# Optimization experiments

Hardware: AMD Instinct MI355X
Metric: run time of the kernel (lower is better)

Reference implementation:

```python
import math
import jax, jax.numpy as jnp
from jax import lax

D_MODEL = 1024
BATCH = 8
SEQ = 4096
DEPTH = 2

GRID_W = 64
CTX_LEN = 256
N_MOD = 6
EPS = 1e-6
ATTN_WIDTH = D_MODEL // 2
LRU_WIDTH = D_MODEL // 4
SGU_WIDTH = D_MODEL - ATTN_WIDTH - LRU_WIDTH
ATTN_HEADS = 4
ATTN_V_DIM = ATTN_WIDTH // ATTN_HEADS
ATTN_QK_DIM = ATTN_V_DIM // 2
ROPE_AXIS_DIM = ATTN_QK_DIM // 2
ROPE_THETA = 10000.0
Q_BLOCK = 128
LRU_HEADS = 4
LRU_BLOCK = LRU_WIDTH // LRU_HEADS
CONV_WIDTH = 4
CONV_PAD_L = 1
LRU_C = 8.0
SGU_GROUPS = 4
SGU_GROUP_DIM = SGU_WIDTH // SGU_GROUPS
CHUNK = 128
FFN_HIDDEN = -(-8 * D_MODEL // (3 * 256)) * 256
Q0 = 0
K0 = ATTN_WIDTH
V0 = 2 * ATTN_WIDTH
LX0 = 3 * ATTN_WIDTH
LG0 = LX0 + LRU_WIDTH
SU0 = LG0 + LRU_WIDTH
SV0 = SU0 + SGU_WIDTH
PROJ_WIDTH = SV0 + SGU_WIDTH


def rmsnorm(x, g):
    xf = x.astype(jnp.float32)
    y = xf * lax.rsqrt(jnp.mean(xf * xf, axis=-1, keepdims=True) + EPS)
    return (y * g).astype(x.dtype)


def modulate(h, shift, scale):
    return h * (1 + scale) + shift


def axial_rope_tables(t_len):
    rows = t_len // GRID_W
    row = jnp.repeat(jnp.arange(rows), GRID_W).astype(jnp.float32)
    col = jnp.tile(jnp.arange(GRID_W), rows).astype(jnp.float32)
    n = ROPE_AXIS_DIM // 2
    inv = ROPE_THETA ** (-jnp.arange(n, dtype=jnp.float32) / n)
    ang_r = row[:, None] * inv[None, :]
    ang_c = col[:, None] * inv[None, :]
    return (jnp.cos(ang_r), jnp.sin(ang_r), jnp.cos(ang_c), jnp.sin(ang_c))


def _rotate(x, cos, sin):
    n = x.shape[-1] // 2
    x1, x2 = x[..., :n], x[..., n:]
    cos = cos[None, :, None, :]
    sin = sin[None, :, None, :]
    return jnp.concatenate([x1 * cos - x2 * sin, x1 * sin + x2 * cos], axis=-1)


def apply_rope(x, tabs):
    cr, sr, cc, sc = tabs
    xr = _rotate(x[..., :ROPE_AXIS_DIM], cr, sr)
    xc = _rotate(x[..., ROPE_AXIS_DIM:], cc, sc)
    return jnp.concatenate([xr, xc], axis=-1).astype(x.dtype)


def diff_attention(q1, q2, k1, k2, v, lam):
    scale = ATTN_QK_DIM ** -0.5
    s1 = jnp.einsum('bqhd,bkhd->bhqk', q1, k1).astype(jnp.float32) * scale
    s2 = jnp.einsum('bqhd,bkhd->bhqk', q2, k2).astype(jnp.float32) * scale
    w = jax.nn.softmax(s1, axis=-1) - lam * jax.nn.softmax(s2, axis=-1)
    return jnp.einsum('bhqk,bkhe->bqhe', w.astype(v.dtype), v)


def attention_mixer(pl, pc, lam_q, lam_k, g_attn, lam_init, tabs, need_ctx):
    B, T = pl.shape[0], pl.shape[1]
    Tc = pc.shape[1]
    H2 = 2 * ATTN_HEADS
    ql = apply_rope(pl[..., Q0:K0].reshape(B, T, H2, ATTN_QK_DIM), tabs)
    kl = apply_rope(pl[..., K0:V0].reshape(B, T, H2, ATTN_QK_DIM), tabs)
    vl = pl[..., V0:LX0].reshape(B, T, ATTN_HEADS, ATTN_V_DIM)
    qc = pc[..., Q0:K0].reshape(B, Tc, H2, ATTN_QK_DIM)
    kc = pc[..., K0:V0].reshape(B, Tc, H2, ATTN_QK_DIM)
    vc = pc[..., V0:LX0].reshape(B, Tc, ATTN_HEADS, ATTN_V_DIM)
    lq = lam_q.astype(jnp.float32)
    lk = lam_k.astype(jnp.float32)
    lam = jnp.exp(jnp.sum(lq[0] * lk[0])) - jnp.exp(jnp.sum(lq[1] * lk[1])) + lam_init
    k1 = jnp.concatenate([kc[:, :, 0::2], kl[:, :, 0::2]], axis=1)
    k2 = jnp.concatenate([kc[:, :, 1::2], kl[:, :, 1::2]], axis=1)
    v = jnp.concatenate([vc, vl], axis=1)
    nb = T // Q_BLOCK
    qb = ql.reshape(B, nb, Q_BLOCK, H2, ATTN_QK_DIM).swapaxes(0, 1)
    ol = lax.map(lambda q: diff_attention(q[:, :, 0::2], q[:, :, 1::2], k1, k2, v, lam), qb)
    ol = ol.swapaxes(0, 1).reshape(B, T, ATTN_HEADS, ATTN_V_DIM)

    def post(o):
        o = rmsnorm(o, g_attn) * (1.0 - lam_init)
        return o.reshape(o.shape[0], o.shape[1], ATTN_WIDTH)

    yl = post(ol)
    yc = None
    if need_ctx:
        oc = diff_attention(qc[:, :, 0::2], qc[:, :, 1::2], kc[:, :, 0::2], kc[:, :, 1::2], vc, lam)
        yc = post(oc)
    return yl, yc


def short_conv(x, w, b):
    T = x.shape[1]
    xp = jnp.pad(x, ((0, 0), (CONV_PAD_L, CONV_WIDTH - 1 - CONV_PAD_L), (0, 0)))
    return sum(xp[:, k:k + T] * w[k] for k in range(CONV_WIDTH)) + b


def block_diag(x, w):
    B, T = x.shape[0], x.shape[1]
    xh = x.reshape(B, T, LRU_HEADS, LRU_BLOCK)
    return jnp.einsum('bthi,hij->bthj', xh, w).reshape(B, T, LRU_WIDTH)


def _combine(e1, e2):
    a1, b1 = e1
    a2, b2 = e2
    return a1 * a2, a2 * b1 + b2


def linear_scan(a, bt, h0, reverse):
    idx = -1 if reverse else 0
    bt = bt.at[:, idx].add(a[:, idx] * h0)
    _, h = lax.associative_scan(_combine, (a, bt), reverse=reverse, axis=1)
    return h


def rglru_direction(xc, w_a, b_a, w_x, b_x, lam, h0, reverse):
    xf = xc.astype(jnp.float32)
    r = jax.nn.sigmoid(block_diag(xf, w_a) + b_a)
    i = jax.nn.sigmoid(block_diag(xf, w_x) + b_x)
    log_a = -LRU_C * r * jax.nn.softplus(-lam)
    a = jnp.exp(log_a)
    bt = jnp.sqrt(jnp.maximum(-jnp.expm1(2.0 * log_a), 0.0)) * (i * xf)
    h = linear_scan(a, bt, h0, reverse)
    final = h[:, 0] if reverse else h[:, -1]
    return h, final


def rglru_mixer(pl, pc, conv_w, conv_b, w_a, b_a, w_x, b_x, lam, need_ctx):
    cl = short_conv(pl[..., LX0:LG0], conv_w, conv_b)
    cc = short_conv(pc[..., LX0:LG0], conv_w, conv_b)
    B = pl.shape[0]
    h0 = jnp.zeros((B, LRU_WIDTH), jnp.float32)
    hl_sum = 0
    hc_sum = 0
    for d, rev in enumerate((False, True)):
        h_c, s_c = rglru_direction(cc, w_a[d], b_a[d], w_x[d], b_x[d], lam[d], h0, rev)
        h_l, _ = rglru_direction(cl, w_a[d], b_a[d], w_x[d], b_x[d], lam[d], s_c, rev)
        hl_sum = hl_sum + h_l
        hc_sum = hc_sum + h_c
    yl = hl_sum.astype(pl.dtype) * jax.nn.gelu(pl[..., LG0:SU0])
    yc = hc_sum.astype(pc.dtype) * jax.nn.gelu(pc[..., LG0:SU0]) if need_ctx else None
    return yl, yc


def sgu_mixer(p, g, w_s, b_s):
    B, T = p.shape[0], p.shape[1]
    u = jax.nn.gelu(p[..., SU0:SV0])
    v = jax.nn.gelu(p[..., SV0:PROJ_WIDTH])
    vn = rmsnorm(v.reshape(B, T, SGU_GROUPS, SGU_GROUP_DIM), g.reshape(SGU_GROUPS, SGU_GROUP_DIM))
    vc = vn.reshape(B, T // CHUNK, CHUNK, SGU_GROUPS, SGU_GROUP_DIM)
    m = jnp.einsum('gpq,bnqgc->bnpgc', w_s, vc) + b_s.T[:, :, None]
    return u * m.reshape(B, T, SGU_WIDTH)


def swiglu(h, wg, wu, wd):
    return (jax.nn.silu(h @ wg) * (h @ wu)) @ wd


def setup_inputs(seed: int = 0) -> dict:
    key = jax.random.key(seed)
    ks = jax.random.split(key, 28)
    f32 = jnp.float32
    L = DEPTH

    def nrm(k, shape, s):
        return jax.random.normal(k, shape, f32) * s

    u = jax.random.uniform(ks[16], (L, 2, LRU_WIDTH), f32, 0.9, 0.999)
    sig = u ** (1.0 / LRU_C)
    lru_lambda = jnp.log(sig) - jnp.log1p(-sig)
    return {
        'x': nrm(ks[0], (BATCH, SEQ, D_MODEL), 1.0),
        'c': nrm(ks[1], (BATCH, D_MODEL), 1.0),
        'ctx': nrm(ks[2], (BATCH, CTX_LEN, D_MODEL), 1.0),
        'c_ctx': nrm(ks[3], (D_MODEL,), 1.0),
        'w_ada': nrm(ks[4], (L, D_MODEL, N_MOD * D_MODEL), 0.5 * D_MODEL ** -0.5),
        'b_ada': nrm(ks[5], (L, N_MOD * D_MODEL), 0.02),
        'g_norm1': 1.0 + nrm(ks[6], (L, D_MODEL), 0.02),
        'g_norm2': 1.0 + nrm(ks[7], (L, D_MODEL), 0.02),
        'w_in': nrm(ks[8], (L, D_MODEL, PROJ_WIDTH), D_MODEL ** -0.5),
        'lam_q': nrm(ks[9], (L, 2, ATTN_QK_DIM), 0.1),
        'lam_k': nrm(ks[10], (L, 2, ATTN_QK_DIM), 0.1),
        'g_attn': 1.0 + nrm(ks[11], (L, ATTN_V_DIM), 0.02),
        'conv_w': nrm(ks[12], (L, CONV_WIDTH, LRU_WIDTH), CONV_WIDTH ** -0.5),
        'conv_b': nrm(ks[13], (L, LRU_WIDTH), 0.02),
        'w_rg_a': nrm(ks[14], (L, 2, LRU_HEADS, LRU_BLOCK, LRU_BLOCK), LRU_BLOCK ** -0.5),
        'b_rg_a': nrm(ks[15], (L, 2, LRU_WIDTH), 0.02),
        'w_rg_x': nrm(ks[17], (L, 2, LRU_HEADS, LRU_BLOCK, LRU_BLOCK), LRU_BLOCK ** -0.5),
        'b_rg_x': nrm(ks[18], (L, 2, LRU_WIDTH), 0.02),
        'lru_lambda': lru_lambda,
        'g_sgu': 1.0 + nrm(ks[19], (L, SGU_WIDTH), 0.02),
        'w_spatial': nrm(ks[20], (L, SGU_GROUPS, CHUNK, CHUNK), CHUNK ** -0.5),
        'b_spatial': 1.0 + nrm(ks[21], (L, SGU_GROUPS, CHUNK), 0.02),
        'w_out': nrm(ks[22], (L, D_MODEL, D_MODEL), D_MODEL ** -0.5),
        'w_ffn_gate': nrm(ks[23], (L, D_MODEL, FFN_HIDDEN), D_MODEL ** -0.5),
        'w_ffn_up': nrm(ks[24], (L, D_MODEL, FFN_HIDDEN), D_MODEL ** -0.5),
        'w_ffn_down': nrm(ks[25], (L, FFN_HIDDEN, D_MODEL), FFN_HIDDEN ** -0.5),
        'g_final': 1.0 + nrm(ks[26], (D_MODEL,), 0.02),
    }


def reference(x, c, ctx, c_ctx, w_ada, b_ada, g_norm1, g_norm2, w_in, lam_q, lam_k, g_attn,
              conv_w, conv_b, w_rg_a, b_rg_a, w_rg_x, b_rg_x, lru_lambda, g_sgu, w_spatial,
              b_spatial, w_out, w_ffn_gate, w_ffn_up, w_ffn_down, g_final):
    S = x.shape[1]
    tabs = axial_rope_tables(S)
    xl, xc = x, ctx
    for l in range(DEPTH):
        last = l == DEPTH - 1
        lam_init = 0.8 - 0.6 * math.exp(-0.3 * l)
        mod_l = jnp.split((jax.nn.silu(c) @ w_ada[l] + b_ada[l])[:, None, :], N_MOD, axis=-1)
        mod_c = jnp.split(jax.nn.silu(c_ctx) @ w_ada[l] + b_ada[l], N_MOD, axis=-1)
        hl = modulate(rmsnorm(xl, g_norm1[l]), mod_l[0], mod_l[1])
        hc = modulate(rmsnorm(xc, g_norm1[l]), mod_c[0], mod_c[1])
        pl = hl @ w_in[l]
        pc = hc @ w_in[l]
        al, ac = attention_mixer(pl, pc, lam_q[l], lam_k[l], g_attn[l], lam_init, tabs, not last)
        rl, rc = rglru_mixer(pl, pc, conv_w[l], conv_b[l], w_rg_a[l], b_rg_a[l], w_rg_x[l],
                             b_rg_x[l], lru_lambda[l], not last)
        sl = sgu_mixer(pl, g_sgu[l], w_spatial[l], b_spatial[l])
        xl = xl + mod_l[2] * (jnp.concatenate([al, rl, sl], axis=-1) @ w_out[l])
        hl2 = modulate(rmsnorm(xl, g_norm2[l]), mod_l[3], mod_l[4])
        xl = xl + mod_l[5] * swiglu(hl2, w_ffn_gate[l], w_ffn_up[l], w_ffn_down[l])
        if not last:
            sc = sgu_mixer(pc, g_sgu[l], w_spatial[l], b_spatial[l])
            xc = xc + mod_c[2] * (jnp.concatenate([ac, rc, sc], axis=-1) @ w_out[l])
            hc2 = modulate(rmsnorm(xc, g_norm2[l]), mod_c[3], mod_c[4])
            xc = xc + mod_c[5] * swiglu(hc2, w_ffn_gate[l], w_ffn_up[l], w_ffn_down[l])
    return rmsnorm(xl, g_final)
```

## Files before the change

kernel.hip:

```cpp
#include <hip/hip_runtime.h>
#include <hip/hip_cooperative_groups.h>
#include <cstdio>
#include <cstdint>
namespace cg = cooperative_groups;

#ifndef MK_SINGLE
#define MK_SINGLE 1
#endif
#ifndef PH_MASK
#define PH_MASK 0xFFFF
#endif
#define EN(k) (((PH_MASK) >> (k)) & 1)
#ifndef PROBE_NDUP
#define PROBE_NDUP 0
#define PROBE_DUP0 0
#define PROBE_DUPSTEP 6
#endif
#ifndef ATT_VAR
#define ATT_VAR 0
#endif

constexpr int NB = 8, SEQ = 4096, CTXL = 256, TB = SEQ + CTXL, MROWS = NB * TB, DM = 1024, PW = 2560, FH = 2816, NF = 2 * FH, NLAYER = 2;
constexpr int Q0c = 0, K0c = 512, V0c = 1024, LX0 = 1536, LG0 = 1792, SU0 = 2048, SV0 = 2304;
constexpr int NMS = 9, NMOD = 6 * DM;
// ... 446 lines not shown
    if (hi == 0) li_l[r32] = l_reg; asm volatile("s_waitcnt lgkmcnt(0)" ::: "memory");
    if (map == 0) {
#pragma unroll
      for (int r = 0; r < 16; ++r) { const float rl = __builtin_amdgcn_rcpf(li_l[crow(r, hi)]);
        stash[(r * 2 + 0) * 64 + lane] = cvtpk(o[0][r] * rl, o[1][r] * rl); stash[(r * 2 + 1) * 64 + lane] = cvtpk(o[2][r] * rl, o[3][r] * rl); SBAR(); }
    } else if (ATT_VAR != 1) {
      char* Yc = (char*)Y; const unsigned yoff = ((q0 + wid * 32) * DM + h * 128 + r32) * 2u;
      float gv[4];
#pragma unroll
      for (int d0 = 0; d0 < 4; ++d0) gv[d0] = gattn[d0 * 32 + r32] * oscale;
      SBAR();
#pragma unroll
      for (int r = 0; r < 16; ++r) { const float rl = lam * __builtin_amdgcn_rcpf(li_l[crow(r, hi)]);
        const unsigned w0 = stash[(r * 2 + 0) * 64 + lane], w1 = stash[(r * 2 + 1) * 64 + lane];
        const float e0 = bflo(w0) - o[0][r] * rl, e1 = bfhi(w0) - o[1][r] * rl, e2 = bflo(w1) - o[2][r] * rl, e3 = bfhi(w1) - o[3][r] * rl;
        float ssq = (e0 * e0 + e1 * e1) + (e2 * e2 + e3 * e3);
        if (ATT_VAR != 3) { ssq += __shfl_xor(ssq, 1); ssq += __shfl_xor(ssq, 2); ssq += __shfl_xor(ssq, 4); ssq += __shfl_xor(ssq, 8); ssq += __shfl_xor(ssq, 16); }
        const float rs = rsqrtf(ssq * (1.f / 128.f) + 1e-6f);
        bf16_t* yr = (bf16_t*)(Yc + (yoff + (unsigned)crow(r, hi) * (DM * 2u)));
        if (ATT_VAR != 4) { yr[0] = f2bf(e0 * rs * gv[0]); yr[32] = f2bf(e1 * rs * gv[1]); yr[64] = f2bf(e2 * rs * gv[2]); yr[96] = f2bf(e3 * rs * gv[3]); } else { yr[0] = f2bf(e0 * rs + e1 + e2 + e3); } SBAR(); }
    }
    __syncthreads();
#undef SLOAD
#undef SWRITE
#undef SWAIT
#undef RESC
  }
}
#undef KSWZ
}
namespace lru {
using att::f32x16; using att::crow;
constexpr int RS = 528;
constexpr int OFF_CL = 0, OFF_YS = 128 * RS;
template <bool PASS2>
__device__ __forceinline__ void lru_unit(char* lds, const bf16_t* __restrict__ P, bf16_t* __restrict__ Y, int b, int c, const float* __restrict__ convw, const float* __restrict__ convb,
                                         const bf16_t* __restrict__ wrg, const float* __restrict__ ba, const float* __restrict__ bx, const float* __restrict__ c8, float* lrus) {
  int tid_ = threadIdx.x; asm volatile("" : "+v"(tid_));
  const int tid = tid_, wid = tid >> 6, lane = tid & 63, r32 = lane & 31, hi = lane >> 5;
  const size_t R0 = (size_t)b * TB + (size_t)c * 128;
  const int seg_lo = (c < 2) ? 0 : CTXL, seg_hi = (c < 2) ? CTXL : TB;
  { const int ch8 = (tid & 31) * 8;
    float w[4][8], bb[8];
#pragma unroll
    for (int k = 0; k < 4; ++k) { const f32x4 a = *(const f32x4*)(convw + k * 256 + ch8), d = *(const f32x4*)(convw + k * 256 + ch8 + 4);
      w[k][0] = a.x; w[k][1] = a.y; w[k][2] = a.z; w[k][3] = a.w; w[k][4] = d.x; w[k][5] = d.y; w[k][6] = d.z; w[k][7] = d.w; }
    { const f32x4 a = *(const f32x4*)(convb + ch8), d = *(const f32x4*)(convb + ch8 + 4); bb[0] = a.x; bb[1] = a.y; bb[2] = a.z; bb[3] = a.w; bb[4] = d.x; bb[5] = d.y; bb[6] = d.z; bb[7] = d.w; }
#pragma unroll 2
    for (int it = tid; it < 4096; it += 512) { const int t = it >> 5; float acc[8];
#pragma unroll
      for (int e = 0; e < 8; ++e) acc[e] = bb[e];
#pragma unroll
      for (int k = 0; k < 4; ++k) { const int tt = c * 128 + t - 1 + k;
        if (tt >= seg_lo && tt < seg_hi) { const u32x4 xv = *(const u32x4*)(P + ((size_t)b * TB + tt) * PW + LX0 + ch8);
          acc[0] += bflo(xv.x) * w[k][0]; acc[1] += bfhi(xv.x) * w[k][1]; acc[2] += bflo(xv.y) * w[k][2]; acc[3] += bfhi(xv.y) * w[k][3];
          acc[4] += bflo(xv.z) * w[k][4]; acc[5] += bfhi(xv.z) * w[k][5]; acc[6] += bflo(xv.w) * w[k][6]; acc[7] += bfhi(xv.w) * w[k][7]; } }
      u32x4 o; o.x = cvtpk(acc[0], acc[1]); o.y = cvtpk(acc[2], acc[3]); o.z = cvtpk(acc[4], acc[5]); o.w = cvtpk(acc[6], acc[7]);
      *(u32x4*)(lds + OFF_CL + t * RS + ch8 * 2) = o; }
  }
  __syncthreads();
  const int hh = wid >> 1, jh = wid & 1, chb = hh * 64 + jh * 32;
#pragma unroll 1
  for (int d = 0; d < 2; ++d) {
    const bf16_t* wa = wrg + ((0 * 2 + d) * 4 + hh) * 4096 + (jh * 32 + r32) * 64 + hi * 8;
    const bf16_t* wx = wrg + ((1 * 2 + d) * 4 + hh) * 4096 + (jh * 32 + r32) * 64 + hi * 8;
    bf16x8 fa[4], fx[4];
#pragma unroll
    for (int k = 0; k < 4; ++k) { fa[k] = *reinterpret_cast<const bf16x8*>(wa + k * 16); fx[k] = *reinterpret_cast<const bf16x8*>(wx + k * 16); }
    float carry[16], Pc[16];
#pragma unroll
    for (int r = 0; r < 16; ++r) { carry[r] = 0.f; Pc[r] = 1.f; }
    if (PASS2) {
#define LRU_STEP(u_) do { const float* sb = lrus + ((((size_t)b * NCHUNK + (u_)) * 2 + d) * 2) * 256 + chb + 4 * hi; \
        _Pragma("unroll") for (int q = 0; q < 4; ++q) { const f32x4 A = *(const f32x4*)(sb + 8 * q), H = *(const f32x4*)(sb + 256 + 8 * q); \
          carry[4 * q] = A.x * carry[4 * q] + H.x; carry[4 * q + 1] = A.y * carry[4 * q + 1] + H.y; carry[4 * q + 2] = A.z * carry[4 * q + 2] + H.z; carry[4 * q + 3] = A.w * carry[4 * q + 3] + H.w; } } while (0)
      if (d == 0) { for (int u = 0; u < c; ++u) LRU_STEP(u); }
      else if (c < 2) { for (int u = 1; u > c; --u) LRU_STEP(u); }
      else { LRU_STEP(1); LRU_STEP(0); for (int u = NCHUNK - 1; u > c; --u) LRU_STEP(u); }
#undef LRU_STEP
    }
    const int lastl = d ? 0 : 31;
#pragma unroll 1
    for (int ti = 0; ti < 4; ++ti) {
      const int tt = d ? 3 - ti : ti;
      char* rowp = lds + OFF_CL + (tt * 32 + r32) * RS;
      f32x16 za = {}, zx = {};
#pragma unroll
      for (int k = 0; k < 4; ++k) { const bf16x8 xb = *reinterpret_cast<const bf16x8*>(rowp + (hh * 64 + k * 16 + hi * 8) * 2);
        za = __builtin_amdgcn_mfma_f32_32x32x16_bf16(fa[k], xb, za, 0, 0, 0); zx = __builtin_amdgcn_mfma_f32_32x32x16_bf16(fx[k], xb, zx, 0, 0, 0); }
      float av[16], bv[16];
#pragma unroll
      for (int q = 0; q < 4; ++q) { const u32x2 cw = *(const u32x2*)(rowp + (chb + 8 * q + 4 * hi) * 2);
        const float clv[4] = {bflo(cw.x), bfhi(cw.x), bflo(cw.y), bfhi(cw.y)};
        const int co = d * 256 + chb + 8 * q + 4 * hi;
        const f32x4 b4 = *(const f32x4*)(ba + co), x4 = *(const f32x4*)(bx + co), c4 = *(const f32x4*)(c8 + co);
        const float bav[4] = {b4.x, b4.y, b4.z, b4.w}, bxv[4] = {x4.x, x4.y, x4.z, x4.w}, c8v[4] = {c4.x, c4.y, c4.z, c4.w};
#pragma unroll
        for (int i = 0; i < 4; ++i) { const int r = 4 * q + i;
          const float rg = sigm(za[r] + bav[i]), ig = sigm(zx[r] + bxv[i]);
          const float a = __expf(-c8v[i] * rg);
          av[r] = a; bv[r] = sqrtf(fmaxf(1.f - a * a, 0.f)) * ig * clv[i]; } }
#pragma unroll
      for (int s = 1; s < 32; s <<= 1) {
        const int srcl = d ? (r32 + s) : (r32 - s);
        const bool valid = (srcl >= 0) && (srcl < 32);
#pragma unroll
        for (int r = 0; r < 16; ++r) {
          const float ap = __shfl(av[r], srcl, 32), bp = __shfl(bv[r], srcl, 32);
          if (valid) { bv[r] = av[r] * bp + bv[r]; av[r] = av[r] * ap; } }
      }
#pragma unroll
      for (int q = 0; q < 4; ++q) { float hv[4];
#pragma unroll
        for (int i = 0; i < 4; ++i) { const int r = 4 * q + i; hv[i] = bv[r] + av[r] * carry[r];
          carry[r] = __shfl(hv[i], lastl, 32);
          if (!PASS2) Pc[r] *= __shfl(av[r], lastl, 32); }
        if (PASS2) { u32x2* yp = (u32x2*)(lds + OFF_YS + (tt * 32 + r32) * RS + (chb + 8 * q + 4 * hi) * 2);
          if (d) { const u32x2 o = *yp; hv[0] += bflo(o.x); hv[1] += bfhi(o.x); hv[2] += bflo(o.y); hv[3] += bfhi(o.y); }
          u32x2 w; w.x = cvtpk(hv[0], hv[1]); w.y = cvtpk(hv[2], hv[3]); *yp = w; } }
    }
    if (!PASS2) { if (r32 == 0) { float* sb = lrus + ((((size_t)b * NCHUNK + c) * 2 + d) * 2) * 256 + chb + 4 * hi;
#pragma unroll
        for (int q = 0; q < 4; ++q) { *(f32x4*)(sb + 8 * q) = (f32x4){Pc[4 * q], Pc[4 * q + 1], Pc[4 * q + 2], Pc[4 * q + 3]};
          *(f32x4*)(sb + 256 + 8 * q) = (f32x4){carry[4 * q], carry[4 * q + 1], carry[4 * q + 2], carry[4 * q + 3]}; } } }
  }
  if (PASS2) {
    __syncthreads();
    const int ch8 = (tid & 31) * 8;
#pragma unroll 2
    for (int it = tid; it < 4096; it += 512) { const int t = it >> 5;
      const u32x4 hv = *(const u32x4*)(lds + OFF_YS + t * RS + ch8 * 2), gv = *(const u32x4*)(P + (R0 + t) * PW + LG0 + ch8);
      u32x4 o; o.x = cvtpk(bflo(hv.x) * bflo(gv.x), bfhi(hv.x) * bfhi(gv.x)); o.y = cvtpk(bflo(hv.y) * bflo(gv.y), bfhi(hv.y) * bfhi(gv.y));
      o.z = cvtpk(bflo(hv.z) * bflo(gv.z), bfhi(hv.z) * bfhi(gv.z)); o.w = cvtpk(bflo(hv.w) * bflo(gv.w), bfhi(hv.w) * bfhi(gv.w));
      *(u32x4*)(Y + (R0 + t) * DM + 512 + ch8) = o; }
  }
  __syncthreads();
}
}

namespace sgu {
using att::f32x16; using att::crow;
constexpr int VS = 272;
__device__ __forceinline__ void sgu_unit(char* lds, const bf16_t* __restrict__ P, bf16_t* __restrict__ Y, int b, int c, const bf16_t* __restrict__ wsp, const float* __restrict__ gsgu, const float* __restrict__ bsp) {
  int tid_ = threadIdx.x; asm volatile("" : "+v"(tid_));
  const int tid = tid_, wid = tid >> 6, lane = tid & 63, r32 = lane & 31, hi = lane >> 5;
  const size_t R0 = (size_t)b * TB + (size_t)c * 128;
  { const int q = tid & 127, g = tid >> 7;
    const bf16_t* vp = P + (R0 + q) * PW + SV0 + g * 64;
    u32x4 xv[8]; float ss = 0.f;
#pragma unroll
    for (int i = 0; i < 8; ++i) { xv[i] = *(const u32x4*)(vp + i * 8);
      const float a0 = bflo(xv[i].x), a1 = bfhi(xv[i].x), a2 = bflo(xv[i].y), a3 = bfhi(xv[i].y), a4 = bflo(xv[i].z), a5 = bfhi(xv[i].z), a6 = bflo(xv[i].w), a7 = bfhi(xv[i].w);
      ss += (a0 * a0 + a1 * a1) + (a2 * a2 + a3 * a3) + (a4 * a4 + a5 * a5) + (a6 * a6 + a7 * a7); }
    const float rs = rsqrtf(ss * (1.f / 64.f) + 1e-6f);
    char* dst = lds + (g * 64) * VS + q * 2;
#pragma unroll
    for (int i = 0; i < 8; ++i) { const float* gp = gsgu + g * 64 + i * 8; const f32x4 g0 = *(const f32x4*)gp, g1 = *(const f32x4*)(gp + 4);
      *(bf16_t*)(dst + (i * 8 + 0) * VS) = f2bf(bflo(xv[i].x) * rs * g0.x); *(bf16_t*)(dst + (i * 8 + 1) * VS) = f2bf(bfhi(xv[i].x) * rs * g0.y);
      *(bf16_t*)(dst + (i * 8 + 2) * VS) = f2bf(bflo(xv[i].y) * rs * g0.z); *(bf16_t*)(dst + (i * 8 + 3) * VS) = f2bf(bfhi(xv[i].y) * rs * g0.w);
      *(bf16_t*)(dst + (i * 8 + 4) * VS) = f2bf(bflo(xv[i].z) * rs * g1.x); *(bf16_t*)(dst + (i * 8 + 5) * VS) = f2bf(bfhi(xv[i].z) * rs * g1.y);
      *(bf16_t*)(dst + (i * 8 + 6) * VS) = f2bf(bflo(xv[i].w) * rs * g1.z); *(bf16_t*)(dst + (i * 8 + 7) * VS) = f2bf(bfhi(xv[i].w) * rs * g1.w); }
  }
  __syncthreads();
  { const int gg = wid >> 1, chalf = wid & 1, cc = gg * 64 + chalf * 32 + r32;
    bf16x8 vb[8];
#pragma unroll
    for (int k = 0; k < 8; ++k) vb[k] = *reinterpret_cast<const bf16x8*>(lds + cc * VS + (k * 16 + hi * 8) * 2);
// ... 90 lines not shown
        if ((++sp & 255u) == 0u) { if (xb_ld(&bar[XB_TMO])) break; if (sp > XB_SPIN_CAP) { atomicAdd(&bar[XB_TMO], 1u); break; } }
    }
    nloc = mine > 0u ? mine : 1u; nx = cnt > 0u ? cnt : 1u;
}

__device__ __forceinline__ void xcd_barrier(const XcdBarrier& b) {
    asm volatile("s_waitcnt vmcnt(0)" ::: "memory");
    __syncthreads();
    if (threadIdx.x == 0) {
        unsigned* bar = b.bar;
        __builtin_amdgcn_s_waitcnt(0);
        unsigned nloc = b.st[0], nx = b.st[1];
        if (nloc == 0u) { xcd_barrier_complete(bar, b.x, nloc, nx); b.st[0] = nloc; b.st[1] = nx; }
        const unsigned old = xb_add(&bar[XB_XSUB(b.x)], 1u);
        const unsigned gen = old / nloc;
        if (old + 1u == (gen + 1u) * nloc) {
            __builtin_amdgcn_fence(__ATOMIC_RELEASE, "agent");
            asm volatile("s_waitcnt vmcnt(0)" ::: "memory");
            const unsigned og = xb_add(&bar[XB_TOP], 1u);
            const unsigned tg = og / nx;
            if (og + 1u == (tg + 1u) * nx) xb_add(&bar[XB_TOPGEN], 1u);
            else XB_SPIN(xb_ld(&bar[XB_TOPGEN]) == tg, bar);
            __builtin_amdgcn_fence(__ATOMIC_ACQUIRE, "agent");
            xb_add(&bar[XB_XGEN(b.x)], 1u);
            asm volatile("s_waitcnt vmcnt(0)" ::: "memory");
        } else {
            XB_SPIN(xb_ld(&bar[XB_XGEN(b.x)]) == gen, bar);
            __builtin_amdgcn_fence(__ATOMIC_ACQUIRE, "agent");
            asm volatile("s_waitcnt vmcnt(0)" ::: "memory");
        }
    }
    __syncthreads();
}
constexpr int NPHASE = 15;
constexpr int LDS_BYTES = 147456;
struct Args { const float* in[27]; float* out; unsigned char* ws; int ph_lo, ph_hi; };
__global__ void __launch_bounds__(512, 2) hybrid_fwd(Args args) {
    extern __shared__ __attribute__((aligned(16))) unsigned char lds_raw[];
    char* lds = (char*)lds_raw;
    LAS unsigned char* ldsl = (LAS unsigned char*)lds_raw;
    const int tid = threadIdx.x, lane = tid & 63, wave = __builtin_amdgcn_readfirstlane(tid >> 6);
    const int G = gridDim.x, bx = blockIdx.x, vcu = (G % 8 == 0) ? (bx % 8) * (G / 8) + bx / 8 : bx;
    unsigned char* ws = args.ws;
    const float* const* in = args.in;
    float* mods = (float*)(ws + WS_MODS); float* shwin = (float*)(ws + WS_SHWIN); float* shwf = (float*)(ws + WS_SHWF);
    float* ropeC = (float*)(ws + WS_ROPE); float* ropeS = ropeC + 1024; float* c8 = (float*)(ws + WS_C8); float* lamv = (float*)(ws + WS_LAM);
    float* rowss = (float*)(ws + WS_ROWSS); float* lrus = (float*)(ws + WS_LRUS); float* xc = (float*)(ws + WS_XC);
    bf16_t* AP = (bf16_t*)(ws + WS_AP); bf16_t* Pb = (bf16_t*)(ws + WS_P); bf16_t* Yb = (bf16_t*)(ws + WS_Y); bf16_t* HM = (bf16_t*)(ws + WS_HMID);
    bf16_t* WSP = (bf16_t*)(ws + WS_WSP); bf16_t* WRG = (bf16_t*)(ws + WS_WRG);
    const int lo = args.ph_lo, hi_ = args.ph_hi;
    volatile LAS unsigned* MISC = (volatile LAS unsigned*)(ldsl + LDS_BYTES - 64);
    if (tid < 16) MISC[tid] = 0u;
    __syncthreads();
    XcdBarrier bar; bar.bar = (unsigned*)(ws + WS_CTL); bar.x = 0; bar.st = nullptr;
    if (hi_ - lo > 1) bar = xcd_barrier_post((unsigned*)(ws + WS_CTL), MISC);
#define IN(k) (lo <= (k) && (k) < hi_)
#define SEAM(k) do { if (IN(k) && IN((k) + 1)) { if ((k) == 0) cg::this_grid().sync(); else xcd_barrier(bar); } } while (0)

    if (EN(0) && IN(0)) {
        { LAS float* scr = (LAS float*)(ldsl + wave * 16384);
          const int gw = vcu * 8 + wave, NGW = G * 8;
          constexpr int I_IN = 16 * 80, I_OUT = 16 * 32, I_G = 16 * 88, I_D = 44 * 32, I_L = I_IN + I_OUT + 2 * I_G + I_D;
          for (int it = gw; it < NLAYER * I_L; it += NGW) {
              const int l = it / I_L; int r = it - l * I_L;
              if (r < I_IN) { transpose_item(in[8] + (size_t)l * DM * PW, DM, PW, (bf16_t*)(ws + WS_WIN + l * SZ_WIN), 32 * (r % 80), scr, r / 80, r % 80, lane); continue; } r -= I_IN;
              if (r < I_OUT) { transpose_item(in[22] + (size_t)l * DM * DM, DM, DM, (bf16_t*)(ws + WS_WOUT + l * SZ_WOUT), 32 * (r % 32), scr, r / 32, r % 32, lane); continue; } r -= I_OUT;
              if (r < 2 * I_G) { const int up = r >= I_G; if (up) r -= I_G; const int nb = r % 88, n0 = 32 * nb;
                  transpose_item(in[up ? 24 : 23] + (size_t)l * DM * FH, DM, FH, (bf16_t*)(ws + WS_WFFN + l * SZ_WFFN), (n0 / 128) * 256 + (n0 % 128) + (up ? 128 : 0), scr, r / 88, nb, lane); continue; } r -= 2 * I_G;
              transpose_item(in[25] + (size_t)l * FH * DM, FH, DM, (bf16_t*)(ws + WS_WDN + l * SZ_WDN), 32 * (r % 32), scr, r / 32, r % 32, lane);
          }
        }
        { const int gt = vcu * 512 + tid, NT = G * 512;
          for (int i = gt; i < 131072; i += NT) WSP[i] = f2bf(in[20][i]);
          for (int i = gt; i < 131072; i += NT) { const int ii = i & 63, j = (i >> 6) & 63, h = (i >> 12) & 3, d = (i >> 14) & 1, mat = (i >> 15) & 1, l = i >> 16;
              WRG[i] = f2bf(in[mat ? 16 : 14][((((size_t)l * 2 + d) * 4 + h) * 64 + ii) * 64 + j]); }
          if (gt < 1024) { const int pos = gt >> 4, j = gt & 15; const float inv = powf(10000.f, -(float)j / 16.f); const float ang = (float)pos * inv; ropeC[gt] = cosf(ang); ropeS[gt] = sinf(ang);
              const float lv = in[18][gt]; c8[gt] = 8.f * log1pf(expf(-lv)); }
          if (gt < NLAYER) { float s0 = 0.f, s1 = 0.f; for (int k = 0; k < 64; ++k) { s0 += in[9][(gt * 2 + 0) * 64 + k] * in[10][(gt * 2 + 0) * 64 + k]; s1 += in[9][(gt * 2 + 1) * 64 + k] * in[10][(gt * 2 + 1) * 64 + k]; }
              lamv[gt] = expf(s0) - expf(s1) + (0.8f - 0.6f * expf(-0.3f * (float)gt)); }
        }
        __syncthreads();
        { LAS float* a_lds = (LAS float*)ldsl; LAS float* red = (LAS float*)(ldsl + 36864);
          for (int i = tid; i < NMS * 1024; i += 512) { const int ms = i >> 10, k = i & 1023; const float v = (ms < 8) ? in[1][ms * 1024 + k] : in[3][k]; a_lds[i] = silu_f(v); }
          __syncthreads();
          for (int it = vcu; it < NLAYER * 96; it += G) { const int l = it / 96, n0 = (it % 96) * 64;
              gemv_item(a_lds, red, in[4] + (size_t)l * DM * NMOD, NMOD, n0, mods + (size_t)l * NMS * NMOD, NMOD, n0, in[5] + (size_t)l * NMOD); }
        }
    }
    SEAM(0);
    if (EN(1) && IN(1)) {
        { LAS float* a_lds = (LAS float*)ldsl; LAS float* red = (LAS float*)(ldsl + 36864);
          for (int it = vcu; it < NLAYER * 128; it += G) { const int l = it / 128, r = it % 128; const int soff = (r < 40) ? 0 : 3 * DM;
              __syncthreads();
              for (int i = tid; i < NMS * 1024; i += 512) a_lds[i] = mods[((size_t)l * NMS + (i >> 10)) * NMOD + soff + (i & 1023)];
              __syncthreads();
              if (r < 40) gemv_item(a_lds, red, in[8] + (size_t)l * DM * PW, PW, r * 64, shwin + (size_t)l * NMS * PW, PW, r * 64, nullptr);
              else { const int up = r >= 84, nb = (r - 40) % 44, n0 = nb * 64;
                  gemv_item(a_lds, red, in[up ? 24 : 23] + (size_t)l * DM * FH, FH, n0, shwf + (size_t)l * NMS * NF, NF, (n0 / 128) * 256 + (n0 % 128) + (up ? 128 : 0), nullptr); } }
        }
        { const int gw = vcu * 8 + wave, NGW = G * 8;
          for (int m = gw; m < MROWS; m += NGW) { const int b = m / TB, t = m - b * TB; const bool ctx = t < CTXL; const int ms = ctx ? 8 : b;
              const float* xr = ctx ? in[2] + ((size_t)b * CTXL + t) * DM : in[0] + ((size_t)b * SEQ + (t - CTXL)) * DM;
              f32x4 v[4]; float s = 0.f;
#pragma unroll
              for (int j = 0; j < 4; ++j) { v[j] = ((const f32x4*)xr)[lane + 64 * j]; s += (v[j].x * v[j].x + v[j].y * v[j].y) + (v[j].z * v[j].z + v[j].w * v[j].w); }
              s = wave_sum(s);
#pragma unroll
              for (int j = 0; j < 4; ++j) { const int col = 4 * lane + 256 * j; const f32x4 g = *(const f32x4*)(in[6] + col), sc = *(const f32x4*)(mods + (size_t)ms * NMOD + DM + col);
                  const f32x4 a = v[j] * g * (sc + 1.f); u32x2 w; w.x = cvtpk(a.x, a.y); w.y = cvtpk(a.z, a.w); *(u32x2*)(AP + (size_t)m * DM + col) = w; }
              if (lane < 16) rowss[(size_t)m * 16 + lane] = (lane == 0) ? s : 0.f; }
        }
    }
    SEAM(1);
#pragma unroll 1
    for (int l = 0; l < NLAYER; ++l) {
        const int pb = 2 + 6 * l; const bool last = (l == NLAYER - 1);
        const float* modl = mods + (size_t)l * NMS * NMOD;
        if (EN(2) && IN(pb)) {
            pg8::Gemm g{AP, (const bf16_t*)(ws + WS_WIN + l * SZ_WIN), MROWS, PW, DM}; pg8::Order S; S.init(MROWS / 256, PW, G, bx, 0);
            EpiInProj E{Pb, rowss, shwin + (size_t)l * NMS * PW, ropeC, ropeS};
            pg8::gemm_phase<EpiInProj, pg8::Order, true, true>(ldsl, g, S, E);
        }
        SEAM(pb);
        if (IN(pb + 1)) {
            if (EN(3)) for (int u = vcu; u < NB * NCHUNK; u += G)
                lru::lru_unit<false>(lds, Pb, Yb, u / NCHUNK, u % NCHUNK, in[12] + l * 1024, in[13] + l * 256, WRG + (size_t)l * 65536, in[15] + l * 512, in[17] + l * 512, c8 + l * 512, lrus);
            if (EN(4)) for (int u = G - 1 - vcu; u < NB * NCHUNK; u += G) { const int c = u % NCHUNK; if (last && c < 2) continue;
                sgu::sgu_unit(lds, Pb, Yb, u / NCHUNK, c, WSP + (size_t)l * 65536, in[19] + l * 256, in[21] + l * 512); }
            const float lam = lamv[l], li = 0.8f - 0.6f * __expf(-0.3f * (float)l);
            if (EN(5)) { const int nu = last ? NB * 4 * 16 : NB * 4 * 17;
                for (int u = vcu; u < nu; u += G) { int bh, qb; if (u < NB * 4 * 16) { bh = u >> 4; qb = (u & 15) + 1; } else { bh = u - NB * 4 * 16; qb = 0; }
                    att::attn_unit(lds, Pb, Yb, bh >> 2, bh & 3, qb, lam, in[11] + l * 128, 1.f - li); } }
        }
        SEAM(pb + 1);
        if (EN(6) && IN(pb + 2)) {
            for (int u = vcu; u < NB * NCHUNK; u += G) { const int c = u % NCHUNK; if (last && c < 2) continue;
                lru::lru_unit<true>(lds, Pb, Yb, u / NCHUNK, c, in[12] + l * 1024, in[13] + l * 256, WRG + (size_t)l * 65536, in[15] + l * 512, in[17] + l * 512, c8 + l * 512, lrus); }
        }
        SEAM(pb + 2);
        if (EN(7) && IN(pb + 3)) {
            pg8::Gemm g{Yb, (const bf16_t*)(ws + WS_WOUT + l * SZ_WOUT), MROWS, DM, DM}; pg8::Order S; S.init(last ? 128 : 136, DM, G, bx, last ? 1 : 0);
            EpiRes E{l == 0 ? in[0] : args.out, l == 0 ? in[2] : xc, args.out, xc, modl + 2 * DM, in[7] + l * DM, modl + 4 * DM, AP, rowss, 1};
            pg8::gemm_phase<EpiRes, pg8::Order, true, true>(ldsl, g, S, E);
        }
        SEAM(pb + 3);
        if (EN(8) && IN(pb + 4)) {
            pg8::Gemm g{AP, (const bf16_t*)(ws + WS_WFFN + l * SZ_WFFN), MROWS, NF, DM}; pg8::Order S; S.init(last ? 128 : 136, NF, G, bx, last ? 1 : 0);
            EpiSwiGLU E{HM, rowss, shwf + (size_t)l * NMS * NF};
            pg8::gemm_phase<EpiSwiGLU, pg8::Order, true, true>(ldsl, g, S, E);
        }
        SEAM(pb + 4);
        if (EN(9) && IN(pb + 5)) {
            pg8::Gemm g{HM, (const bf16_t*)(ws + WS_WDN + l * SZ_WDN), MROWS, DM, FH}; pg8::Order S; S.init(last ? 128 : 136, DM, G, bx, last ? 1 : 0);
            const int ln = last ? l : l + 1;
            EpiRes E{args.out, xc, args.out, xc, modl + 5 * DM, in[6] + ln * DM, mods + (size_t)ln * NMS * NMOD + DM, AP, rowss, last ? 0 : 1};
            pg8::gemm_phase<EpiRes, pg8::Order, true, true>(ldsl, g, S, E);
        }
        SEAM(pb + 5);
    }
    if (EN(10) && IN(14)) {
        const int gw = vcu * 8 + wave, NGW = G * 8;
        for (int m = gw; m < NB * SEQ; m += NGW) { const int b = m / SEQ, t = m - b * SEQ; const size_t row = (size_t)b * TB + CTXL + t;
            const float rstd = row_rstd(rowss, row); f32x4* xr = (f32x4*)(args.out + (size_t)m * DM);
#pragma unroll
            for (int j = 0; j < 4; ++j) { const f32x4 g = *(const f32x4*)(in[26] + 4 * lane + 256 * j); xr[lane + 64 * j] = xr[lane + 64 * j] * rstd * g; } }
    }
#undef IN
#undef SEAM
}

extern "C" void kernel_launch(void* const* d_in, const int* in_sizes, int n_in, void* d_out, int out_size, void* d_ws, size_t ws_size, hipStream_t stream) {
    static int grid = 0;
    if (grid == 0) {
        if (n_in != 27 || out_size != NB * SEQ * DM || ws_size < WS_TOTAL) { fprintf(stderr, "kernel_launch: unexpected shapes (n_in %d out %d ws %zu need %zu)\n", n_in, out_size, ws_size, (size_t)WS_END); grid = -1; return; }
        int dev = 0, cus = 0, per_cu = 0;
        (void)hipGetDevice(&dev); (void)hipDeviceGetAttribute(&cus, hipDeviceAttributeMultiprocessorCount, dev);
        if (hipFuncSetAttribute((const void*)hybrid_fwd, hipFuncAttributeMaxDynamicSharedMemorySize, LDS_BYTES) != hipSuccess) { fprintf(stderr, "kernel_launch: hipFuncSetAttribute failed\n"); grid = -1; return; }
        (void)hipOccupancyMaxActiveBlocksPerMultiprocessor(&per_cu, (const void*)hybrid_fwd, 512, LDS_BYTES);
        if (per_cu < 1) { fprintf(stderr, "kernel_launch: occupancy query says %d blocks per CU\n", per_cu); per_cu = 1; }
        (void)hipGetLastError();
        grid = cus;
    }
    if (grid < 0) return;
    if (hipMemsetAsync((char*)d_ws + WS_CTL, 0, WS_CTL_BYTES, stream) != hipSuccess) { fprintf(stderr, "kernel_launch: memset failed\n"); return; }
    Args a{};
    for (int i = 0; i < 27; ++i) a.in[i] = (const float*)d_in[i];
    a.out = (float*)d_out; a.ws = (unsigned char*)d_ws;
#if MK_SINGLE
    a.ph_lo = 0; a.ph_hi = NPHASE;
    { void* kargs[] = {&a}; hipError_t e = hipLaunchCooperativeKernel((const void*)hybrid_fwd, dim3(grid), dim3(512), kargs, LDS_BYTES, stream);
      if (e != hipSuccess) fprintf(stderr, "cooperative launch failed: %s (grid %d)\n", hipGetErrorString(e), grid); }
#else
    for (int pp = 0; pp < NPHASE + PROBE_NDUP; ++pp) { const int p = pp < NPHASE ? pp : PROBE_DUP0 + (pp - NPHASE) * PROBE_DUPSTEP; a.ph_lo = p; a.ph_hi = p + 1;
        void* kargs[] = {&a}; hipError_t e = hipLaunchCooperativeKernel((const void*)hybrid_fwd, dim3(grid), dim3(512), kargs, LDS_BYTES, stream);
        if (e != hipSuccess) { fprintf(stderr, "cooperative launch %d failed: %s (grid %d)\n", p, hipGetErrorString(e), grid); break; } }
#endif
}
```

Measured before the change: 3.905 ms.

## Rework RG-LRU chunk unit: register conv window, DPP scan, LDS carry prefix

The depthwise conv now loads an 11-row register window per thread and computes 8 consecutive outputs, instead of reloading 4 rows from global memory per output. The pass-2 cross-chunk carry is computed once per channel by all 512 threads and staged in LDS, replacing per-wave serial loops over chunk summaries. The intra-chunk scan uses DPP row shifts in place of __shfl, with backward direction handled by reversing token order. The gate biases are hoisted out of the token loop, address arithmetic moves to 32-bit, and workspace pointers become macros to reduce register pressure. The trade-offs are more VGPRs for the register window, more LDS for the carry buffer, and the DPP masks must be correct for the backward scan.

New measurement: 3.675 ms. 1.06x faster.

```diff
diff --git a/kernel.hip b/kernel.hip
--- a/kernel.hip
+++ b/kernel.hip
@@ -502,31 +502,54 @@
 namespace lru {
 using att::f32x16; using att::crow;
 constexpr int RS = 528;
-constexpr int OFF_CL = 0, OFF_YS = 128 * RS;
+constexpr int OFF_CL = 0, OFF_YS = 128 * RS, OFF_CY = 2 * 128 * RS;
+template <int CTRL, int RMASK> __device__ __forceinline__ float dppf(float oldv, float src) {
+  return __int_as_float(__builtin_amdgcn_update_dpp(__float_as_int(oldv), __float_as_int(src), CTRL, RMASK, 0xF, false));
+}
 template <bool PASS2>
 __device__ __forceinline__ void lru_unit(char* lds, const bf16_t* __restrict__ P, bf16_t* __restrict__ Y, int b, int c, const float* __restrict__ convw, const float* __restrict__ convb,
                                          const bf16_t* __restrict__ wrg, const float* __restrict__ ba, const float* __restrict__ bx, const float* __restrict__ c8, float* lrus) {
   int tid_ = threadIdx.x; asm volatile("" : "+v"(tid_));
   const int tid = tid_, wid = tid >> 6, lane = tid & 63, r32 = lane & 31, hi = lane >> 5;
-  const size_t R0 = (size_t)b * TB + (size_t)c * 128;
+  const unsigned R0 = (unsigned)b * TB + (unsigned)c * 128;
   const int seg_lo = (c < 2) ? 0 : CTXL, seg_hi = (c < 2) ? CTXL : TB;
-  { const int ch8 = (tid & 31) * 8;
+  const char* Pc = (const char*)P;
+  {
+    const int ch8 = (tid & 31) * 8, t0 = (tid >> 5) * 8;
+    u32x4 xr[11];
+#pragma unroll
+    for (int i = 0; i < 11; ++i) { const int tt = c * 128 + t0 - 1 + i;
+      if (tt >= seg_lo && tt < seg_hi) xr[i] = *(const u32x4*)(Pc + (((unsigned)b * TB + (unsigned)tt) * PW + LX0 + ch8) * 2u); else xr[i] = (u32x4){0u, 0u, 0u, 0u}; }
     float w[4][8], bb[8];
 #pragma unroll
     for (int k = 0; k < 4; ++k) { const f32x4 a = *(const f32x4*)(convw + k * 256 + ch8), d = *(const f32x4*)(convw + k * 256 + ch8 + 4);
       w[k][0] = a.x; w[k][1] = a.y; w[k][2] = a.z; w[k][3] = a.w; w[k][4] = d.x; w[k][5] = d.y; w[k][6] = d.z; w[k][7] = d.w; }
     { const f32x4 a = *(const f32x4*)(convb + ch8), d = *(const f32x4*)(convb + ch8 + 4); bb[0] = a.x; bb[1] = a.y; bb[2] = a.z; bb[3] = a.w; bb[4] = d.x; bb[5] = d.y; bb[6] = d.z; bb[7] = d.w; }
-#pragma unroll 2
-    for (int it = tid; it < 4096; it += 512) { const int t = it >> 5; float acc[8];
+#pragma unroll
+    for (int i = 0; i < 8; ++i) { float acc[8];
 #pragma unroll
       for (int e = 0; e < 8; ++e) acc[e] = bb[e];
 #pragma unroll
-      for (int k = 0; k < 4; ++k) { const int tt = c * 128 + t - 1 + k;
-        if (tt >= seg_lo && tt < seg_hi) { const u32x4 xv = *(const u32x4*)(P + ((size_t)b * TB + tt) * PW + LX0 + ch8);
-          acc[0] += bflo(xv.x) * w[k][0]; acc[1] += bfhi(xv.x) * w[k][1]; acc[2] += bflo(xv.y) * w[k][2]; acc[3] += bfhi(xv.y) * w[k][3];
-          acc[4] += bflo(xv.z) * w[k][4]; acc[5] += bfhi(xv.z) * w[k][5]; acc[6] += bflo(xv.w) * w[k][6]; acc[7] += bfhi(xv.w) * w[k][7]; } }
+      for (int k = 0; k < 4; ++k) { const u32x4 xv = xr[i + k];
+        acc[0] += bflo(xv.x) * w[k][0]; acc[1] += bfhi(xv.x) * w[k][1]; acc[2] += bflo(xv.y) * w[k][2]; acc[3] += bfhi(xv.y) * w[k][3];
+        acc[4] += bflo(xv.z) * w[k][4]; acc[5] += bfhi(xv.z) * w[k][5]; acc[6] += bflo(xv.w) * w[k][6]; acc[7] += bfhi(xv.w) * w[k][7]; }
       u32x4 o; o.x = cvtpk(acc[0], acc[1]); o.y = cvtpk(acc[2], acc[3]); o.z = cvtpk(acc[4], acc[5]); o.w = cvtpk(acc[6], acc[7]);
-      *(u32x4*)(lds + OFF_CL + t * RS + ch8 * 2) = o; }
+      *(u32x4*)(lds + OFF_CL + (t0 + i) * RS + ch8 * 2) = o; }
+  }
+  if (PASS2) {
+    const int d = tid >> 8, ch = tid & 255;
+    const int np = d ? (c < 2 ? 1 - c : NCHUNK + 1 - c) : c;
+    float cy = 0.f;
+    const float* sb = lrus + ((size_t)b * NCHUNK * 4 + (size_t)d * 2) * 256 + ch;
+    if (np > 0) { float A[NCHUNK], H[NCHUNK];
+#pragma unroll
+      for (int i = 0; i < NCHUNK; ++i) { int p = i < np ? i : np - 1;
+        const int u = d ? (c < 2 ? 1 - p : (p == 0 ? 1 : (p == 1 ? 0 : NCHUNK + 1 - p))) : p;
+        A[i] = sb[(size_t)u * 1024]; H[i] = sb[(size_t)u * 1024 + 256]; }
+#pragma unroll
+      for (int i = 0; i < NCHUNK; ++i) if (i < np) cy = A[i] * cy + H[i];
+    }
+    ((float*)(lds + OFF_CY))[tid] = cy;
   }
   __syncthreads();
   const int hh = wid >> 1, jh = wid & 1, chb = hh * 64 + jh * 32;
@@ -537,23 +560,22 @@
     bf16x8 fa[4], fx[4];
 #pragma unroll
     for (int k = 0; k < 4; ++k) { fa[k] = *reinterpret_cast<const bf16x8*>(wa + k * 16); fx[k] = *reinterpret_cast<const bf16x8*>(wx + k * 16); }
-    float carry[16], Pc[16];
-#pragma unroll
-    for (int r = 0; r < 16; ++r) { carry[r] = 0.f; Pc[r] = 1.f; }
-    if (PASS2) {
-#define LRU_STEP(u_) do { const float* sb = lrus + ((((size_t)b * NCHUNK + (u_)) * 2 + d) * 2) * 256 + chb + 4 * hi; \
-        _Pragma("unroll") for (int q = 0; q < 4; ++q) { const f32x4 A = *(const f32x4*)(sb + 8 * q), H = *(const f32x4*)(sb + 256 + 8 * q); \
-          carry[4 * q] = A.x * carry[4 * q] + H.x; carry[4 * q + 1] = A.y * carry[4 * q + 1] + H.y; carry[4 * q + 2] = A.z * carry[4 * q + 2] + H.z; carry[4 * q + 3] = A.w * carry[4 * q + 3] + H.w; } } while (0)
-      if (d == 0) { for (int u = 0; u < c; ++u) LRU_STEP(u); }
-      else if (c < 2) { for (int u = 1; u > c; --u) LRU_STEP(u); }
-      else { LRU_STEP(1); LRU_STEP(0); for (int u = NCHUNK - 1; u > c; --u) LRU_STEP(u); }
-#undef LRU_STEP
-    }
-    const int lastl = d ? 0 : 31;
+    float carry[16], Pc_[16], bav[16], bxv[16], c8v[16];
+#pragma unroll
+    for (int q = 0; q < 4; ++q) { const int co = d * 256 + chb + 8 * q + 4 * hi;
+      const f32x4 b4 = *(const f32x4*)(ba + co), x4 = *(const f32x4*)(bx + co), c4 = *(const f32x4*)(c8 + co);
+      bav[4 * q] = b4.x; bav[4 * q + 1] = b4.y; bav[4 * q + 2] = b4.z; bav[4 * q + 3] = b4.w; bxv[4 * q] = x4.x; bxv[4 * q + 1] = x4.y; bxv[4 * q + 2] = x4.z; bxv[4 * q + 3] = x4.w;
+      c8v[4 * q] = c4.x; c8v[4 * q + 1] = c4.y; c8v[4 * q + 2] = c4.z; c8v[4 * q + 3] = c4.w; }
+#pragma unroll
+    for (int r = 0; r < 16; ++r) { carry[r] = 0.f; Pc_[r] = 1.f; }
+    if (PASS2) { const float* cyp = (const float*)(lds + OFF_CY) + d * 256 + chb + 4 * hi;
+#pragma unroll
+      for (int q = 0; q < 4; ++q) { const f32x4 v = *(const f32x4*)(cyp + 8 * q); carry[4 * q] = v.x; carry[4 * q + 1] = v.y; carry[4 * q + 2] = v.z; carry[4 * q + 3] = v.w; } }
+    const int tokl = d ? 31 - r32 : r32;
 #pragma unroll 1
     for (int ti = 0; ti < 4; ++ti) {
       const int tt = d ? 3 - ti : ti;
-      char* rowp = lds + OFF_CL + (tt * 32 + r32) * RS;
+      char* rowp = lds + OFF_CL + (tt * 32 + tokl) * RS;
       f32x16 za = {}, zx = {};
 #pragma unroll
       for (int k = 0; k < 4; ++k) { const bf16x8 xb = *reinterpret_cast<const bf16x8*>(rowp + (hh * 64 + k * 16 + hi * 8) * 2);
@@ -562,47 +584,38 @@
 #pragma unroll
       for (int q = 0; q < 4; ++q) { const u32x2 cw = *(const u32x2*)(rowp + (chb + 8 * q + 4 * hi) * 2);
         const float clv[4] = {bflo(cw.x), bfhi(cw.x), bflo(cw.y), bfhi(cw.y)};
-        const int co = d * 256 + chb + 8 * q + 4 * hi;
-        const f32x4 b4 = *(const f32x4*)(ba + co), x4 = *(const f32x4*)(bx + co), c4 = *(const f32x4*)(c8 + co);
-        const float bav[4] = {b4.x, b4.y, b4.z, b4.w}, bxv[4] = {x4.x, x4.y, x4.z, x4.w}, c8v[4] = {c4.x, c4.y, c4.z, c4.w};
 #pragma unroll
         for (int i = 0; i < 4; ++i) { const int r = 4 * q + i;
-          const float rg = sigm(za[r] + bav[i]), ig = sigm(zx[r] + bxv[i]);
-          const float a = __expf(-c8v[i] * rg);
+          const float rg = sigm(za[r] + bav[r]), ig = sigm(zx[r] + bxv[r]);
+          const float a = __expf(-c8v[r] * rg);
           av[r] = a; bv[r] = sqrtf(fmaxf(1.f - a * a, 0.f)) * ig * clv[i]; } }
-#pragma unroll
-      for (int s = 1; s < 32; s <<= 1) {
-        const int srcl = d ? (r32 + s) : (r32 - s);
-        const bool valid = (srcl >= 0) && (srcl < 32);
-#pragma unroll
-        for (int r = 0; r < 16; ++r) {
-          const float ap = __shfl(av[r], srcl, 32), bp = __shfl(bv[r], srcl, 32);
-          if (valid) { bv[r] = av[r] * bp + bv[r]; av[r] = av[r] * ap; } }
-      }
+#define LRU_SCAN(CTRL, RM) _Pragma("unroll") for (int r = 0; r < 16; ++r) { const float ap = dppf<CTRL, RM>(1.f, av[r]), bp = dppf<CTRL, RM>(0.f, bv[r]); bv[r] = av[r] * bp + bv[r]; av[r] = av[r] * ap; }
+      LRU_SCAN(0x111, 0xF) LRU_SCAN(0x112, 0xF) LRU_SCAN(0x114, 0xF) LRU_SCAN(0x118, 0xF) LRU_SCAN(0x142, 0xA)
+#undef LRU_SCAN
 #pragma unroll
       for (int q = 0; q < 4; ++q) { float hv[4];
 #pragma unroll
         for (int i = 0; i < 4; ++i) { const int r = 4 * q + i; hv[i] = bv[r] + av[r] * carry[r];
-          carry[r] = __shfl(hv[i], lastl, 32);
-          if (!PASS2) Pc[r] *= __shfl(av[r], lastl, 32); }
-        if (PASS2) { u32x2* yp = (u32x2*)(lds + OFF_YS + (tt * 32 + r32) * RS + (chb + 8 * q + 4 * hi) * 2);
+          carry[r] = __shfl(hv[i], 31, 32);
+          if (!PASS2) Pc_[r] *= __shfl(av[r], 31, 32); }
+        if (PASS2) { u32x2* yp = (u32x2*)(lds + OFF_YS + (tt * 32 + tokl) * RS + (chb + 8 * q + 4 * hi) * 2);
           if (d) { const u32x2 o = *yp; hv[0] += bflo(o.x); hv[1] += bfhi(o.x); hv[2] += bflo(o.y); hv[3] += bfhi(o.y); }
           u32x2 w; w.x = cvtpk(hv[0], hv[1]); w.y = cvtpk(hv[2], hv[3]); *yp = w; } }
     }
     if (!PASS2) { if (r32 == 0) { float* sb = lrus + ((((size_t)b * NCHUNK + c) * 2 + d) * 2) * 256 + chb + 4 * hi;
 #pragma unroll
-        for (int q = 0; q < 4; ++q) { *(f32x4*)(sb + 8 * q) = (f32x4){Pc[4 * q], Pc[4 * q + 1], Pc[4 * q + 2], Pc[4 * q + 3]};
+        for (int q = 0; q < 4; ++q) { *(f32x4*)(sb + 8 * q) = (f32x4){Pc_[4 * q], Pc_[4 * q + 1], Pc_[4 * q + 2], Pc_[4 * q + 3]};
           *(f32x4*)(sb + 256 + 8 * q) = (f32x4){carry[4 * q], carry[4 * q + 1], carry[4 * q + 2], carry[4 * q + 3]}; } } }
   }
   if (PASS2) {
     __syncthreads();
     const int ch8 = (tid & 31) * 8;
-#pragma unroll 2
-    for (int it = tid; it < 4096; it += 512) { const int t = it >> 5;
-      const u32x4 hv = *(const u32x4*)(lds + OFF_YS + t * RS + ch8 * 2), gv = *(const u32x4*)(P + (R0 + t) * PW + LG0 + ch8);
+#pragma unroll
+    for (int i = 0; i < 8; ++i) { const int t = (tid >> 5) + 16 * i;
+      const u32x4 hv = *(const u32x4*)(lds + OFF_YS + t * RS + ch8 * 2), gv = *(const u32x4*)(Pc + ((R0 + t) * PW + LG0 + ch8) * 2u);
       u32x4 o; o.x = cvtpk(bflo(hv.x) * bflo(gv.x), bfhi(hv.x) * bfhi(gv.x)); o.y = cvtpk(bflo(hv.y) * bflo(gv.y), bfhi(hv.y) * bfhi(gv.y));
       o.z = cvtpk(bflo(hv.z) * bflo(gv.z), bfhi(hv.z) * bfhi(gv.z)); o.w = cvtpk(bflo(hv.w) * bflo(gv.w), bfhi(hv.w) * bfhi(gv.w));
-      *(u32x4*)(Y + (R0 + t) * DM + 512 + ch8) = o; }
+      *(u32x4*)((char*)Y + ((R0 + t) * DM + 512 + ch8) * 2u) = o; }
   }
   __syncthreads();
 }
@@ -759,6 +772,8 @@
     }
     __syncthreads();
 }
+typedef __attribute__((address_space(1))) unsigned char g_u8;
+__device__ __forceinline__ unsigned char* lau(unsigned char* p) { asm volatile("" : "+s"(p)); return (unsigned char*)(g_u8*)p; }
 constexpr int NPHASE = 15;
 constexpr int LDS_BYTES = 147456;
 struct Args { const float* in[27]; float* out; unsigned char* ws; int ph_lo, ph_hi; };
@@ -766,15 +781,27 @@
     extern __shared__ __attribute__((aligned(16))) unsigned char lds_raw[];
     char* lds = (char*)lds_raw;
     LAS unsigned char* ldsl = (LAS unsigned char*)lds_raw;
-    const int tid = threadIdx.x, lane = tid & 63, wave = __builtin_amdgcn_readfirstlane(tid >> 6);
+    const int tid = threadIdx.x, wave = __builtin_amdgcn_readfirstlane(tid >> 6);
+#define LANE_LOCAL int lane_ = threadIdx.x; asm volatile("" : "+v"(lane_)); const int lane = lane_ & 63;
     const int G = gridDim.x, bx = blockIdx.x, vcu = (G % 8 == 0) ? (bx % 8) * (G / 8) + bx / 8 : bx;
     unsigned char* ws = args.ws;
     const float* const* in = args.in;
-    float* mods = (float*)(ws + WS_MODS); float* shwin = (float*)(ws + WS_SHWIN); float* shwf = (float*)(ws + WS_SHWF);
-    float* ropeC = (float*)(ws + WS_ROPE); float* ropeS = ropeC + 1024; float* c8 = (float*)(ws + WS_C8); float* lamv = (float*)(ws + WS_LAM);
-    float* rowss = (float*)(ws + WS_ROWSS); float* lrus = (float*)(ws + WS_LRUS); float* xc = (float*)(ws + WS_XC);
-    bf16_t* AP = (bf16_t*)(ws + WS_AP); bf16_t* Pb = (bf16_t*)(ws + WS_P); bf16_t* Yb = (bf16_t*)(ws + WS_Y); bf16_t* HM = (bf16_t*)(ws + WS_HMID);
-    bf16_t* WSP = (bf16_t*)(ws + WS_WSP); bf16_t* WRG = (bf16_t*)(ws + WS_WRG);
+#define mods ((float*)(ws + WS_MODS))
+#define shwin ((float*)(ws + WS_SHWIN))
+#define shwf ((float*)(ws + WS_SHWF))
+#define ropeC ((float*)(ws + WS_ROPE))
+#define ropeS ((float*)(ws + WS_ROPE + 4096))
+#define c8 ((float*)(ws + WS_C8))
+#define lamv ((float*)(ws + WS_LAM))
+#define rowss ((float*)(ws + WS_ROWSS))
+#define lrus ((float*)(ws + WS_LRUS))
+#define xc ((float*)(ws + WS_XC))
+#define AP ((bf16_t*)(ws + WS_AP))
+#define Pb ((bf16_t*)(ws + WS_P))
+#define Yb ((bf16_t*)(ws + WS_Y))
+#define HM ((bf16_t*)(ws + WS_HMID))
+#define WSP ((bf16_t*)(ws + WS_WSP))
+#define WRG ((bf16_t*)(ws + WS_WRG))
     const int lo = args.ph_lo, hi_ = args.ph_hi;
     volatile LAS unsigned* MISC = (volatile LAS unsigned*)(ldsl + LDS_BYTES - 64);
     if (tid < 16) MISC[tid] = 0u;
@@ -785,7 +812,7 @@
 #define SEAM(k) do { if (IN(k) && IN((k) + 1)) { if ((k) == 0) cg::this_grid().sync(); else xcd_barrier(bar); } } while (0)
 
     if (EN(0) && IN(0)) {
-        { LAS float* scr = (LAS float*)(ldsl + wave * 16384);
+        { LANE_LOCAL LAS float* scr = (LAS float*)(ldsl + wave * 16384);
           const int gw = vcu * 8 + wave, NGW = G * 8;
           constexpr int I_IN = 16 * 80, I_OUT = 16 * 32, I_G = 16 * 88, I_D = 44 * 32, I_L = I_IN + I_OUT + 2 * I_G + I_D;
           for (int it = gw; it < NLAYER * I_L; it += NGW) {
@@ -825,7 +852,7 @@
               else { const int up = r >= 84, nb = (r - 40) % 44, n0 = nb * 64;
                   gemv_item(a_lds, red, in[up ? 24 : 23] + (size_t)l * DM * FH, FH, n0, shwf + (size_t)l * NMS * NF, NF, (n0 / 128) * 256 + (n0 % 128) + (up ? 128 : 0), nullptr); } }
         }
-        { const int gw = vcu * 8 + wave, NGW = G * 8;
+        { LANE_LOCAL const int gw = vcu * 8 + wave, NGW = G * 8;
           for (int m = gw; m < MROWS; m += NGW) { const int b = m / TB, t = m - b * TB; const bool ctx = t < CTXL; const int ms = ctx ? 8 : b;
               const float* xr = ctx ? in[2] + ((size_t)b * CTXL + t) * DM : in[0] + ((size_t)b * SEQ + (t - CTXL)) * DM;
               f32x4 v[4]; float s = 0.f;
@@ -886,7 +913,7 @@
         SEAM(pb + 5);
     }
     if (EN(10) && IN(14)) {
-        const int gw = vcu * 8 + wave, NGW = G * 8;
+        LANE_LOCAL const int gw = vcu * 8 + wave, NGW = G * 8;
         for (int m = gw; m < NB * SEQ; m += NGW) { const int b = m / SEQ, t = m - b * SEQ; const size_t row = (size_t)b * TB + CTXL + t;
             const float rstd = row_rstd(rowss, row); f32x4* xr = (f32x4*)(args.out + (size_t)m * DM);
 #pragma unroll
@@ -894,6 +921,22 @@
     }
 #undef IN
 #undef SEAM
+#undef mods
+#undef shwin
+#undef shwf
+#undef ropeC
+#undef ropeS
+#undef c8
+#undef lamv
+#undef rowss
+#undef lrus
+#undef xc
+#undef AP
+#undef Pb
+#undef Yb
+#undef HM
+#undef WSP
+#undef WRG
 }
 
 extern "C" void kernel_launch(void* const* d_in, const int* in_sizes, int n_in, void* d_out, int out_size, void* d_ws, size_t ws_size, hipStream_t stream) {
```
